# Kernel tuning notes

Measured on AMD Instinct MI355X. Metric: run time of the kernel, lower is better.

The kernel has to match this reference:

```python
import math
import jax, jax.numpy as jnp
from jax import lax
import numpy as np

D_MODEL = 2048
BATCH = 16
SEQ = 256
DEPTH = 4
DEC_BATCH = 8
DEC_SEQ = 4096
PAST_LEN = 256

GRID_W = 64
HY_C = 512
HY_ORDER = 2
SHORT_K = 3
FILT_EMB = 33
FILT_HID = 64
HY_FAST_DECAY = 0.3
HY_SLOW_DECAY = 1.5
HY_TARGET = 1e-2
CM_HEADS = 4
CM_HD = 128
CM_C = CM_HEADS * CM_HD
CHUNK = 128
N_HEADS = 8
N_KV_HEADS = 2
HEAD_DIM = 128
GQA = N_HEADS // N_KV_HEADS
ATT_C = N_HEADS * HEAD_DIM
Q_BLOCK = 128
ROPE_THETA = 10000.0
ROPE_AXIS = HEAD_DIM // 2
D_MIX = HY_C + CM_C + ATT_C
SPLITS = ((HY_ORDER + 1) * HY_C, HY_C, CM_C, CM_C, CM_C, ATT_C, N_KV_HEADS * HEAD_DIM, N_KV_HEADS * HEAD_DIM, ATT_C)
D_IN = sum(SPLITS)
EPS = 1e-6
DN_ALPHA = (2 * DEPTH) ** 0.25
DN_BETA = (8 * DEPTH) ** -0.25


F32 = jnp.float32


def _layernorm(x, g, b):
    xf = x.astype(F32)
    mu = jnp.mean(xf, axis=-1, keepdims=True)
    var = jnp.mean(jnp.square(xf - mu), axis=-1, keepdims=True)
    return ((xf - mu) * lax.rsqrt(var + EPS) * g.astype(F32) + b.astype(F32)).astype(x.dtype)


def _rmsnorm(x, g):
    xf = x.astype(F32)
    return (xf * lax.rsqrt(jnp.mean(xf * xf, axis=-1, keepdims=True) + EPS) * g.astype(F32)).astype(x.dtype)


def _short_conv(z, w, b):
    L = z.shape[1]
    pad = SHORT_K // 2
    zp = jnp.pad(z, ((0, 0), (pad, SHORT_K - 1 - pad), (0, 0)))
    out = zp[:, 0:L] * w[0]
    for k in range(1, SHORT_K):
        out = out + zp[:, k:k + L] * w[k]
    return out + b


def _implicit_filters(L, w1, b1, w2, b2, w3, freq):
    pos = jnp.arange(L, dtype=F32)
    t = pos / max(L - 1, 1)
    bands = (FILT_EMB - 1) // 2
    fb = jnp.linspace(1e-4, bands - 1, bands, dtype=F32)
    ang = (2.0 * math.pi / L) * pos[:, None] * fb[None, :]
    feats = jnp.concatenate([t[:, None], jnp.cos(ang), -jnp.sin(ang)], axis=-1)
    fr = freq.astype(F32)
    h = jnp.sin(fr * (feats @ w1.astype(F32) + b1.astype(F32)))
    h = jnp.sin(fr * (h @ w2.astype(F32) + b2.astype(F32)))
    h = (h @ w3.astype(F32)).reshape(L, HY_ORDER, HY_C)
    dist = jnp.abs(pos - (L // 2)) / (L / 2.0)
    deltas = jnp.abs(jnp.linspace(math.log(HY_TARGET) / HY_SLOW_DECAY,
                                  math.log(HY_TARGET) / HY_FAST_DECAY, HY_C, dtype=F32))
    window = jnp.exp(-dist[:, None] * deltas[None, :])
    return h * window[:, None, :]


def _centred_fftconv(z, h, skip):
    L = z.shape[1]
    n = 2 * L
    zf = jnp.fft.rfft(z, n=n, axis=1)
    hf = jnp.fft.rfft(h, n=n, axis=0)
    y = jnp.fft.irfft(zf * hf[None], n=n, axis=1)[:, L // 2:L // 2 + L]
    return y + skip * z


def _hyena(zin, conv_w, conv_b, w1, b1, w2, b2, w3, freq, skip):
    L = zin.shape[1]
    z = _short_conv(zin, conv_w, conv_b).astype(F32)
    h = _implicit_filters(L, w1, b1, w2, b2, w3, freq)
    y = z[..., :HY_C]
    for n in range(HY_ORDER):
        gate_n = z[..., (n + 1) * HY_C:(n + 2) * HY_C]
        y = gate_n * _centred_fftconv(y, h[:, n], skip[n].astype(F32))
    return y.astype(zin.dtype)


def _chunk_mlp(u, v, ln_g, ln_b, w_s, b_s):
    B, L, _ = v.shape
    v = _layernorm(v, ln_g, ln_b)
    vc = v.reshape(B, L // CHUNK, CHUNK, CM_HEADS, CM_HD)
    s = jnp.einsum('hpq,bnqhc->bnphc', w_s, vc) + b_s.T[None, None, :, :, None]
    return u * s.reshape(B, L, CM_C)


def _rope_axis(x, ang):
    F = ang.shape[-1]
    cos = jnp.cos(ang)[None, :, None, :].astype(x.dtype)
    sin = jnp.sin(ang)[None, :, None, :].astype(x.dtype)
    x1, x2 = x[..., :F], x[..., F:]
    return jnp.concatenate([x1 * cos - x2 * sin, x1 * sin + x2 * cos], axis=-1)


def _rope_2d(x, row_ang, col_ang):
    return jnp.concatenate([_rope_axis(x[..., :ROPE_AXIS], row_ang),
                            _rope_axis(x[..., ROPE_AXIS:], col_ang)], axis=-1)


def _block_attention(q, k, v):
    B, L, H, D = q.shape
    nb = L // Q_BLOCK
    qb = q.reshape(B, nb, Q_BLOCK, N_KV_HEADS, GQA, D).transpose(1, 0, 2, 3, 4, 5)
    scale = 1.0 / math.sqrt(D)

    def one_block(qblk):
        s = jnp.einsum('bqkgd,bskd->bkgqs', qblk, k).astype(F32) * scale
        p = jax.nn.softmax(s, axis=-1).astype(v.dtype)
        return jnp.einsum('bkgqs,bskd->bqkgd', p, v)

    o = lax.map(one_block, qb)
    return o.transpose(1, 0, 2, 3, 4, 5).reshape(B, L, H * D)


def _mixer_layer(x, shift, scale, gate, w_in, hy_conv_w, hy_conv_b, hy_f_w1, hy_f_b1, hy_f_w2, hy_f_b2,
                 hy_f_w3, hy_f_freq, hy_skip, cm_ln_g, cm_ln_b, cm_w_s, cm_b_s, q_norm_g, k_norm_g,
                 w_out, ln_g, ln_b, ctx_k, ctx_v, rope):
    B, L, _ = x.shape
    h = x * (1 + scale) + shift
    p = h @ w_in
    idx = np.cumsum(SPLITS)[:-1].tolist()
    hy_z, hy_g, cm_u, cm_v, cm_g, q, k, v, at_g = jnp.split(p, idx, axis=-1)
    y_hy = _hyena(hy_z, hy_conv_w, hy_conv_b, hy_f_w1, hy_f_b1, hy_f_w2, hy_f_b2, hy_f_w3, hy_f_freq,
                  hy_skip) * jax.nn.silu(hy_g)
    y_cm = _chunk_mlp(cm_u, cm_v, cm_ln_g, cm_ln_b, cm_w_s, cm_b_s) * jax.nn.silu(cm_g)
    q = _rmsnorm(q.reshape(B, L, N_HEADS, HEAD_DIM), q_norm_g)
    k = _rmsnorm(k.reshape(B, L, N_KV_HEADS, HEAD_DIM), k_norm_g)
    v = v.reshape(B, L, N_KV_HEADS, HEAD_DIM)
    if ctx_k is None:
        k_all, v_all = k, v
    else:
        row_ang, col_ang = rope
        q = _rope_2d(q, row_ang, col_ang)
        k_all = jnp.concatenate([_rope_2d(k, row_ang, col_ang), ctx_k], axis=1)
        v_all = jnp.concatenate([v, ctx_v], axis=1)
    y_at = _block_attention(q, k_all, v_all) * jax.nn.silu(at_g)
    out = jnp.concatenate([y_hy, y_cm, y_at], axis=-1) @ w_out
    x_new = _layernorm(DN_ALPHA * x + gate * out, ln_g, ln_b)
    return x_new, k, v


def setup_inputs(seed: int = 0) -> dict:
    key = jax.random.key(seed)
    ks = jax.random.split(key, 32)

    def nrm(k, shape, s=1.0):
        return jax.random.normal(k, shape, dtype=F32) * s

    return {
        "x_prompt": nrm(ks[0], (BATCH, SEQ, D_MODEL)),
        "x_sample": nrm(ks[1], (DEC_BATCH, DEC_SEQ, D_MODEL)),
        "cache_k": nrm(ks[2], (DEC_BATCH, DEPTH, PAST_LEN, N_KV_HEADS, HEAD_DIM)),
        "cache_v": nrm(ks[3], (DEC_BATCH, DEPTH, PAST_LEN, N_KV_HEADS, HEAD_DIM)),
        "c": nrm(ks[4], (DEC_BATCH, D_MODEL)),
        "c_ctx": nrm(ks[5], (D_MODEL,)),
        "w_mod": nrm(ks[6], (DEPTH, D_MODEL, 3 * D_MODEL), 0.5 * D_MODEL ** -0.5),
        "b_mod": nrm(ks[7], (DEPTH, 3 * D_MODEL), 0.01),
        "w_in": nrm(ks[8], (DEPTH, D_MODEL, D_IN), D_MODEL ** -0.5),
        "hy_conv_w": nrm(ks[9], (DEPTH, SHORT_K, (HY_ORDER + 1) * HY_C), SHORT_K ** -0.5),
        "hy_conv_b": nrm(ks[10], (DEPTH, (HY_ORDER + 1) * HY_C), 0.01),
        "hy_f_w1": nrm(ks[11], (DEPTH, FILT_EMB, FILT_HID), FILT_EMB ** -0.5),
        "hy_f_b1": nrm(ks[12], (DEPTH, FILT_HID), 0.1),
        "hy_f_w2": nrm(ks[13], (DEPTH, FILT_HID, FILT_HID), FILT_HID ** -0.5),
        "hy_f_b2": nrm(ks[14], (DEPTH, FILT_HID), 0.1),
        "hy_f_w3": nrm(ks[15], (DEPTH, FILT_HID, HY_ORDER * HY_C), 0.1 * FILT_HID ** -0.5),
        "hy_f_freq": 1.0 + nrm(ks[16], (DEPTH, FILT_HID), 0.01),
        "hy_skip": nrm(ks[17], (DEPTH, HY_ORDER, HY_C)),
        "cm_ln_g": 1.0 + nrm(ks[18], (DEPTH, CM_C), 0.01),
        "cm_ln_b": nrm(ks[19], (DEPTH, CM_C), 0.01),
        "cm_w_s": nrm(ks[20], (DEPTH, CM_HEADS, CHUNK, CHUNK), CHUNK ** -0.5),
        "cm_b_s": 1.0 + nrm(ks[21], (DEPTH, CM_HEADS, CHUNK), 0.01),
        "q_norm_g": 1.0 + nrm(ks[22], (DEPTH, HEAD_DIM), 0.01),
        "k_norm_g": 1.0 + nrm(ks[23], (DEPTH, HEAD_DIM), 0.01),
        "w_out": nrm(ks[24], (DEPTH, D_MIX, D_MODEL), DN_BETA * D_MIX ** -0.5),
        "ln_g": 1.0 + nrm(ks[25], (DEPTH, D_MODEL), 0.01),
        "ln_b": nrm(ks[26], (DEPTH, D_MODEL), 0.01),
    }


def reference(x_prompt, x_sample, cache_k, cache_v, c, c_ctx, w_mod, b_mod, w_in, hy_conv_w, hy_conv_b,
              hy_f_w1, hy_f_b1, hy_f_w2, hy_f_b2, hy_f_w3, hy_f_freq, hy_skip, cm_ln_g, cm_ln_b, cm_w_s,
              cm_b_s, q_norm_g, k_norm_g, w_out, ln_g, ln_b):
    L_lat = x_sample.shape[1]
    rows = L_lat // GRID_W
    row = jnp.repeat(jnp.arange(rows, dtype=F32), GRID_W)
    col = jnp.tile(jnp.arange(GRID_W, dtype=F32), rows)
    inv = ROPE_THETA ** (-jnp.arange(0, ROPE_AXIS, 2, dtype=F32) / ROPE_AXIS)
    row_ang = row[:, None] * inv[None, :]
    col_ang = col[:, None] * inv[None, :]

    xp = x_prompt
    xs = x_sample
    new_k = []
    new_v = []
    for l in range(DEPTH):
        lp = (w_in[l], hy_conv_w[l], hy_conv_b[l], hy_f_w1[l], hy_f_b1[l], hy_f_w2[l], hy_f_b2[l],
              hy_f_w3[l], hy_f_freq[l], hy_skip[l], cm_ln_g[l], cm_ln_b[l], cm_w_s[l], cm_b_s[l],
              q_norm_g[l], k_norm_g[l], w_out[l], ln_g[l], ln_b[l])
        m_ctx = jax.nn.silu(c_ctx) @ w_mod[l] + b_mod[l]
        sh, sc, gt = jnp.split(m_ctx, 3, axis=-1)
        xp, k_l, v_l = _mixer_layer(xp, sh, sc, gt, *lp, ctx_k=None, ctx_v=None, rope=None)
        new_k.append(k_l)
        new_v.append(v_l)
        m_lat = (jax.nn.silu(c) @ w_mod[l] + b_mod[l])[:, None, :]
        sh, sc, gt = jnp.split(m_lat, 3, axis=-1)
        xs, _, _ = _mixer_layer(xs, sh, sc, gt, *lp, ctx_k=cache_k[:, l], ctx_v=cache_v[:, l],
                                rope=(row_ang, col_ang))
    new_cache_k = jnp.stack(new_k, axis=1)
    new_cache_v = jnp.stack(new_v, axis=1)
    return (xp, xs, new_cache_k, new_cache_v)
```

## Files before the change

kernel.hip:

```cpp
#include <hip/hip_runtime.h>
#include <hip/hip_cooperative_groups.h>
#include <cstdio>
#include <cstdint>
namespace cg = cooperative_groups;

#ifndef MULTI_LAUNCH
#define MULTI_LAUNCH 0
#endif
#ifndef PMASK
#define PMASK 0xFFF
#endif
#ifndef DUP
#define DUP 0
#endif
#ifndef HYABL
#define HYABL 0
#endif

struct Args {
    const float* in[27]; float* out; unsigned char* ws; int ph_lo, ph_hi;
};
typedef const __attribute__((address_space(4))) Args* KArgsP;
template <class T> __device__ __forceinline__ T* as_global(T* p) { return (T*)(__attribute__((address_space(1))) T*)p; }
__device__ __forceinline__ Args load_args() {
// ... 212 lines not shown
        if constexpr (ALIGN_EPI) { if (wr == 0) PG8_BAR; }
        if constexpr (!Epi::AFTER_DRAIN) { E(acc, cur, wr, wc, fr, fq); S.done(cur); }
        if (!has_next) break;
#pragma unroll
        for (int a = 0; a < 2; ++a)
#pragma unroll
            for (int b = 0; b < 2; ++b)
#pragma unroll
                for (int m = 0; m < 4; ++m)
#pragma unroll
                    for (int n = 0; n < 2; ++n) acc[a][b][m][n] = (f32x4){0.f, 0.f, 0.f, 0.f};
        cur = nxt; cA = nA; cB = nB; ++ui;
        if constexpr (ALIGN_EPI) { if (wr == 1) PG8_BAR; }
    }
    PG8_WAIT_V(0);
    if constexpr (!ALIGN_EPI) { if (wr == 0) PG8_BAR; }
    PG8_BAR;
#undef PG8_SA
#undef PG8_SB
#undef PG8_STAGE
#undef PG8_LDA
#undef PG8_LDB
#undef PG8_MMA
#undef PG8_WAIT_V
#undef PG8_WAIT_L
#undef PG8_BAR
#undef PG8_SCHED
}
}

typedef unsigned short bf16;
typedef short bf16x8 __attribute__((ext_vector_type(8)));
typedef short s16x4 __attribute__((ext_vector_type(4)));
typedef float f32x4 __attribute__((ext_vector_type(4)));
typedef float f32x2 __attribute__((ext_vector_type(2)));
typedef float f32x16 __attribute__((ext_vector_type(16)));
typedef unsigned u32x4 __attribute__((ext_vector_type(4)));
typedef unsigned u32x2 __attribute__((ext_vector_type(2)));

__device__ __forceinline__ unsigned f2bf(float f) { unsigned u = __builtin_bit_cast(unsigned, f); return (u + 0x7fffu + ((u >> 16) & 1u)) >> 16; }
__device__ __forceinline__ unsigned pk2(float lo, float hi) { return pg8::cvt_pk_bf16(lo, hi); }
__device__ __forceinline__ float bflo(unsigned w) { return __builtin_bit_cast(float, w << 16); }
__device__ __forceinline__ float bfhi(unsigned w) { return __builtin_bit_cast(float, w & 0xffff0000u); }
__device__ __forceinline__ float bf2f(bf16 h) { return __builtin_bit_cast(float, (unsigned)h << 16); }
__device__ __forceinline__ float wave_sum(float v) {
#pragma unroll
    for (int o = 1; o < 64; o <<= 1) v += __shfl_xor(v, o);
    return v;
}
__device__ __forceinline__ float silu_f(float v) { return v * __builtin_amdgcn_rcpf(1.f + __builtin_amdgcn_exp2f(-1.4426950408889634f * v)); }
__device__ __forceinline__ float hw_sin(float rad) { float r = rad * 0.15915494309189535f; r = r - floorf(r); return __builtin_amdgcn_sinf(r); }
__device__ __forceinline__ float hw_cos(float rad) { float r = rad * 0.15915494309189535f; r = r - floorf(r); return __builtin_amdgcn_cosf(r); }

constexpr int DM = 2048, DIN = 6144, NL = 4;
constexpr int MP = 4096, MROWS = 36864;
constexpr int LP = 256, LS = 4096, SKV_S = 4352;
constexpr float ALPHA = 1.681792830507429f;
constexpr float LN_EPS = 1e-6f;
constexpr int PST = 4096;
constexpr int C_CMU = 0, C_CMV = 512, C_CMG = 1024, C_Q = 1536, C_K = 2560, C_V = 2816, C_ATG = 3072;
constexpr int FLEN_S = 4096 + 128 + 16, FLEN_P = 256 + 64 + 16;
constexpr size_t MiB = 1u << 20;
constexpr size_t WS_MOD = 1 * MiB;
constexpr size_t WS_FS = 2 * MiB;
constexpr size_t WS_FP = 36 * MiB;
constexpr size_t WS_WIN = 40 * MiB;
constexpr size_t WS_WOUT = 136 * MiB;
constexpr size_t WS_H = 168 * MiB;
constexpr size_t WS_P = 312 * MiB;
constexpr size_t WS_ZT = 600 * MiB;
constexpr size_t WS_MIX = 744 * MiB;
constexpr size_t WS_KL = 888 * MiB, WS_VL = 906 * MiB;
constexpr size_t WS_KP = 924 * MiB, WS_VP = 926 * MiB;
constexpr size_t WS_H2 = 928 * MiB;
constexpr size_t WS_STATS = 936 * MiB; static_assert(WS_STATS == ((size_t)936u << 20) && WS_MOD == ((size_t)1u << 20) && WS_P == ((size_t)312u << 20), "EpiResid hard-codes these two offsets");
constexpr size_t WS_YT = 940 * MiB;
constexpr size_t WS_END = 976 * MiB;
constexpr int LDS_BYTES = 163840;


__device__ __forceinline__ void p0_transpose_item(const float* W, int K, int N, bf16* WT, float* scr, int item, int lane) {
    const int nblk = N / 32, kb = item / nblk, nb = item % nblk, k0 = 64 * kb, n0 = 32 * nb;
#pragma unroll 8
    for (int i = 0; i < 32; ++i) { const int kk = 2 * i + (lane >> 5); scr[kk * 33 + (lane & 31)] = __builtin_nontemporal_load(W + (size_t)(k0 + kk) * N + n0 + (lane & 31)); }
    asm volatile("s_waitcnt lgkmcnt(0)" ::: "memory");
    const int c = lane & 7;
#pragma unroll
    for (int j = 0; j < 4; ++j) { const int n = (lane >> 3) + 8 * j; const float* s = scr + (8 * c) * 33 + n;
        u32x4 o; o.x = pk2(s[0 * 33], s[1 * 33]); o.y = pk2(s[2 * 33], s[3 * 33]); o.z = pk2(s[4 * 33], s[5 * 33]); o.w = pk2(s[6 * 33], s[7 * 33]);
        *(u32x4*)(WT + (size_t)(n0 + n) * K + k0 + 8 * c) = o; }
    asm volatile("s_waitcnt lgkmcnt(0)" ::: "memory");
}

__device__ __forceinline__ void phase0(const Args& a, char* lds, int tid, int lane, int wave, int G) {
    const int gw = blockIdx.x * 8 + wave, NGW = G * 8;
    {
        float* h2buf = (float*)(a.ws + WS_H2);
        for (int task = gw; task < NL * 4352; task += NGW) {
            const int l = task / 4352, tt = task % 4352; const int L = tt < 256 ? 256 : 4096; const int pos = tt < 256 ? tt : tt - 256;
            const float* w1 = a.in[11] + l * 33 * 64; const float* b1 = a.in[12] + l * 64; const float* w2 = a.in[13] + l * 64 * 64; const float* b2 = a.in[14] + l * 64;
            const float fr = a.in[16][l * 64 + lane];
            float pre = b1[lane] + ((float)pos / (float)(L - 1)) * w1[lane];
#pragma unroll
            for (int i = 0; i < 16; ++i) {
                const float fb = 1e-4f + (float)i * ((15.0f - 1e-4f) / 15.0f);
                float rev = ((float)pos * fb) / (float)L; rev = rev - floorf(rev);
                const float cs = __builtin_amdgcn_cosf(rev), sn = __builtin_amdgcn_sinf(rev);
                pre += cs * w1[(1 + i) * 64 + lane] - sn * w1[(17 + i) * 64 + lane];
            }
            const float h1 = hw_sin(fr * pre);
            float pre2 = b2[lane];
#pragma unroll 16
            for (int i = 0; i < 64; ++i) pre2 += __shfl(h1, i) * w2[i * 64 + lane];
            h2buf[(size_t)(l * 4352 + tt) * 64 + lane] = hw_sin(fr * pre2);
        }
    }
    {
        float* scr = (float*)(lds + wave * 8448);
        constexpr int I_IN = 32 * 192, I_OUT = 32 * 64;
        for (int it = gw; it < NL * (I_IN + I_OUT); it += NGW) {
            const int l = it / (I_IN + I_OUT); int r = it % (I_IN + I_OUT);
            if (r < I_IN) p0_transpose_item(a.in[8] + (size_t)l * 2048 * 6144, 2048, 6144, (bf16*)(a.ws + WS_WIN) + (size_t)l * 6144 * 2048, scr, r, lane);
            else p0_transpose_item(a.in[24] + (size_t)l * 2048 * 2048, 2048, 2048, (bf16*)(a.ws + WS_WOUT) + (size_t)l * 2048 * 2048, scr, r - I_IN, lane);
        }
    }
    __syncthreads();
    {
        float* sil = (float*)lds;
        float* red = (float*)(lds + 2048 * 12 * 4);
        for (int idx = tid; idx < 9 * 2048; idx += 512) { const int cond = idx >> 11, k = idx & 2047;
            const float v = cond < 8 ? a.in[4][cond * 2048 + k] : a.in[5][k]; sil[k * 12 + cond] = silu_f(v); }
        __syncthreads();
        float* mod = (float*)(a.ws + WS_MOD);
        for (int item = blockIdx.x; item < NL * 96; item += G) {
            const int l = item / 96, n0 = (item % 96) * 64;
            const float* wm = a.in[6] + (size_t)l * 2048 * 6144 + n0 + lane;
            float acc[9];
#pragma unroll
            for (int c = 0; c < 9; ++c) acc[c] = 0.f;
#pragma unroll 8
            for (int kk = 0; kk < 256; ++kk) { const int k = wave * 256 + kk; const float wv = __builtin_nontemporal_load(wm + (size_t)k * 6144);
                const f32x4 s0 = *(const f32x4*)(sil + k * 12), s1 = *(const f32x4*)(sil + k * 12 + 4); const float s8 = sil[k * 12 + 8];
                acc[0] += s0[0] * wv; acc[1] += s0[1] * wv; acc[2] += s0[2] * wv; acc[3] += s0[3] * wv;
                acc[4] += s1[0] * wv; acc[5] += s1[1] * wv; acc[6] += s1[2] * wv; acc[7] += s1[3] * wv; acc[8] += s8 * wv; }
#pragma unroll
            for (int c = 0; c < 9; ++c) red[(wave * 9 + c) * 64 + lane] = acc[c];
            __syncthreads();
            for (int idx = tid; idx < 576; idx += 512) { const int c = idx >> 6, ln = idx & 63; float s = a.in[7][l * 6144 + n0 + ln];
#pragma unroll
                for (int w = 0; w < 8; ++w) s += red[(w * 9 + c) * 64 + ln];
                mod[(size_t)(l * 9 + c) * 6144 + n0 + ln] = s; }
            __syncthreads();
        }
    }
}

__device__ __forceinline__ void phase_filt2(const Args& a, char* lds, int tid, int G) {
    const float* h2buf = (const float*)(a.ws + WS_H2);
    float* h2s = (float*)lds;
    for (int item = blockIdx.x; item < NL * 2 * 34; item += G) {
        const int l = item / 68, r = item % 68, order = r / 34, ch = r % 34;
        const bool isS = ch < 32; const int L = isS ? 4096 : 256, P = isS ? 64 : 32, FLEN = isS ? FLEN_S : FLEN_P;
        const int t0 = isS ? ch * 128 : (ch - 32) * 128, ttbase = isS ? 256 : 0;
        const int c = tid;
        bf16* R = (bf16*)(a.ws + (isS ? WS_FS : WS_FP)) + (size_t)((l * 2 + order) * 512 + c) * FLEN;
        __syncthreads();
        for (int idx = tid; idx < 128 * 64; idx += 512) h2s[idx] = h2buf[(size_t)(l * 4352 + ttbase + t0) * 64 + idx];
        float w3r[64];
#pragma unroll
        for (int i = 0; i < 64; ++i) w3r[i] = a.in[15][(size_t)(l * 64 + i) * 1024 + order * 512 + c];
        __syncthreads();
        const float la = -4.605170185988091f / 1.5f, lb = -4.605170185988091f / 0.3f;
        const float delta = fabsf(la + (lb - la) * ((float)c / 511.0f));
        const int OFF = L / 2 + P;
        for (int tl = 0; tl < 128; ++tl) {
            const int t = t0 + tl; float s = 0.f;
#pragma unroll
            for (int i = 0; i < 64; i += 4) { const f32x4 hv = *(const f32x4*)(h2s + tl * 64 + i); s += hv[0] * w3r[i] + hv[1] * w3r[i + 1] + hv[2] * w3r[i + 2] + hv[3] * w3r[i + 3]; }
            const float dist = fabsf((float)(t - L / 2)) / (float)(L / 2);
            const float val = s * __expf(-dist * delta);
            R[OFF - (t - L / 2)] = (bf16)f2bf(val);
        }
        if (t0 == 0) { for (int i = 0; i <= P; ++i) R[i] = 0; for (int i = L + P + 1; i < FLEN; ++i) R[i] = 0; }
    }
    __syncthreads();
}

__device__ __forceinline__ void phase_adaln(const Args& a, int l, int lane, int wave, int G) {
    const int gw = blockIdx.x * 8 + wave, NGW = G * 8;
    float* X = a.out; const bf16* Ub = (const bf16*)a.out; const bf16* Ul = (const bf16*)(a.ws + WS_P);
    bf16* H = (bf16*)(a.ws + WS_H); const float* mod = (const float*)(a.ws + WS_MOD); float* stats = (float*)(a.ws + WS_STATS);
    const bool do_ln = l > 0, write_h = l < NL;
    const float* lg = a.in[25] + (do_ln ? (l - 1) * 2048 : 0); const float* lb = a.in[26] + (do_ln ? (l - 1) * 2048 : 0);
    f32x4 g8[8], b8[8];
#pragma unroll
    for (int j = 0; j < 8; ++j) { const int col = 512 * (j >> 1) + 8 * lane + 4 * (j & 1); g8[j] = do_ln ? *(const f32x4*)(lg + col) : (f32x4){1.f, 1.f, 1.f, 1.f}; b8[j] = do_ln ? *(const f32x4*)(lb + col) : (f32x4){0.f, 0.f, 0.f, 0.f}; }
    const int per = (MROWS / 2 + NGW - 1) / NGW, rp0 = gw * per, rp1 = (rp0 + per < MROWS / 2) ? rp0 + per : MROWS / 2;
    f32x4 sh8[8], sc8[8]; int ccur = -1;
#pragma unroll
    for (int j = 0; j < 8; ++j) { sh8[j] = (f32x4){0.f, 0.f, 0.f, 0.f}; sc8[j] = (f32x4){1.f, 1.f, 1.f, 1.f}; }
    for (int rowp = rp0; rowp < rp1; ++rowp) {
        f32x4 v[2][8]; float s[2] = {0.f, 0.f};
#pragma unroll
        for (int rr = 0; rr < 2; ++rr) { const int row = 2 * rowp + rr;
            if (l > 0) { const bf16* ub = ((l < NL) ? Ub : Ul) + (size_t)row * 2048 + 8 * lane;
#pragma unroll
                for (int j = 0; j < 4; ++j) { const u32x4 w = __builtin_nontemporal_load((const u32x4*)(ub + 512 * j));
                    v[rr][2 * j] = (f32x4){bflo(w.x), bfhi(w.x), bflo(w.y), bfhi(w.y)}; v[rr][2 * j + 1] = (f32x4){bflo(w.z), bfhi(w.z), bflo(w.w), bfhi(w.w)}; }
            } else { const float* src = (row < MP ? a.in[0] + (size_t)row * 2048 : a.in[1] + (size_t)(row - MP) * 2048) + 8 * lane;
#pragma unroll
                for (int j = 0; j < 4; ++j) { v[rr][2 * j] = __builtin_nontemporal_load((const f32x4*)(src + 512 * j)); v[rr][2 * j + 1] = __builtin_nontemporal_load((const f32x4*)(src + 512 * j + 4)); } } }
#pragma unroll
        for (int rr = 0; rr < 2; ++rr) { const int row = 2 * rowp + rr;
#pragma unroll
        for (int j = 0; j < 8; ++j) s[rr] += (v[rr][j][0] + v[rr][j][1]) + (v[rr][j][2] + v[rr][j][3]);
        if (do_ln) {
            const float mean = wave_sum(s[rr]) * (1.f / 2048.f); float q = 0.f;
#pragma unroll
            for (int j = 0; j < 8; ++j) { v[rr][j] = v[rr][j] - mean; q += (v[rr][j][0] * v[rr][j][0] + v[rr][j][1] * v[rr][j][1]) + (v[rr][j][2] * v[rr][j][2] + v[rr][j][3] * v[rr][j][3]); }
            const float rstd = 1.f / sqrtf(wave_sum(q) * (1.f / 2048.f) + LN_EPS);
            if (write_h && lane == 0) *(f32x2*)(stats + 2 * (size_t)row) = (f32x2){mean, rstd};
#pragma unroll
            for (int j = 0; j < 8; ++j) v[rr][j] = v[rr][j] * rstd * g8[j] + b8[j];
        }
        if (!write_h) {
#pragma unroll
            for (int j = 0; j < 8; ++j) __builtin_nontemporal_store(v[rr][j], (f32x4*)(X + (size_t)row * 2048 + 512 * (j >> 1) + 8 * lane + 4 * (j & 1)));
        } else {
            const int cond = row < MP ? 8 : ((row - MP) >> 12);
            if (cond != ccur) { ccur = cond; const float* m = mod + (size_t)(l * 9 + cond) * 6144;
#pragma unroll
                for (int j = 0; j < 8; ++j) { const int col = 512 * (j >> 1) + 8 * lane + 4 * (j & 1); sh8[j] = *(const f32x4*)(m + col); sc8[j] = *(const f32x4*)(m + 2048 + col) + 1.f; } }
#pragma unroll
            for (int j = 0; j < 4; ++j) { const int col = 512 * j + 8 * lane;
                const f32x4 h0 = v[rr][2 * j] * sc8[2 * j] + sh8[2 * j], h1 = v[rr][2 * j + 1] * sc8[2 * j + 1] + sh8[2 * j + 1];
                u32x4 w; w.x = pk2(h0[0], h0[1]); w.y = pk2(h0[2], h0[3]); w.z = pk2(h1[0], h1[1]); w.w = pk2(h1[2], h1[3]);
                *(u32x4*)(H + (size_t)row * 2048 + col) = w; }
        }
        }
    }
}

__device__ __forceinline__ void prep_qkv(const Args& a, int l, int lane, int wave, int G) {
    const int gw = blockIdx.x * 8 + wave, NGW = G * 8;
    bf16* P = (bf16*)(a.ws + WS_P);
    bf16* KL = (bf16*)(a.ws + WS_KL); bf16* VL = (bf16*)(a.ws + WS_VL); bf16* KP = (bf16*)(a.ws + WS_KP); bf16* VP = (bf16*)(a.ws + WS_VP);
    float* nck = a.out + (size_t)MROWS * 2048; float* ncv = nck + (size_t)16 * 4 * 256 * 256;
    const int d0 = 8 * (lane & 15), hsub = lane >> 4;
    const f32x4 qg0 = *(const f32x4*)(a.in[22] + l * 128 + d0), qg1 = *(const f32x4*)(a.in[22] + l * 128 + d0 + 4);
    const f32x4 kg0 = *(const f32x4*)(a.in[23] + l * 128 + d0), kg1 = *(const f32x4*)(a.in[23] + l * 128 + d0 + 4);
    const int axis = (lane & 15) >> 3, half = (lane >> 2) & 1, f0 = 8 * (lane & 3);
    float inv[8];
#pragma unroll
    for (int i = 0; i < 8; ++i) inv[i] = exp2f(-(float)(f0 + i) * (13.287712379549449f / 32.f));
    for (int rowp = gw; rowp < MROWS / 2; rowp += NGW) {
        u32x4 rw[2][3], cmv[2];
#pragma unroll
        for (int rr = 0; rr < 2; ++rr) { const bf16* prow = P + (size_t)(2 * rowp + rr) * PST;
            cmv[rr] = *(const u32x4*)(prow + C_CMV + 8 * lane);
#pragma unroll
            for (int j = 0; j < 3; ++j) rw[rr][j] = *(const u32x4*)(prow + C_Q + 512 * j + 8 * lane); }
#pragma unroll
        for (int rr = 0; rr < 2; ++rr) {
        const int row = 2 * rowp + rr;
        {
            const u32x4 w = cmv[rr]; float x[8] = {bflo(w.x), bfhi(w.x), bflo(w.y), bfhi(w.y), bflo(w.z), bfhi(w.z), bflo(w.w), bfhi(w.w)}; float sm = 0.f;
#pragma unroll
            for (int j = 0; j < 8; ++j) sm += x[j];
            const float mean = wave_sum(sm) * (1.f / 512.f); float qq = 0.f;
#pragma unroll
            for (int j = 0; j < 8; ++j) { x[j] -= mean; qq += x[j] * x[j]; }
            const float rstd = 1.f / sqrtf(wave_sum(qq) * (1.f / 512.f) + LN_EPS);
            if (lane == 0) *(f32x2*)((float*)(a.ws + WS_STATS + 512 * 1024) + 2 * (size_t)row) = (f32x2){mean, rstd};
        }
        const bool lat = row >= MP; int b, s; float cs[8], sn[8];
        if (lat) { b = (row - MP) >> 12; s = (row - MP) & 4095; const float pos = (float)(axis ? (s & 63) : (s >> 6));
#pragma unroll
            for (int i = 0; i < 8; ++i) { const float ang = pos * inv[i]; cs[i] = hw_cos(ang); sn[i] = hw_sin(ang); } }
        else { b = row >> 8; s = row & 255;
#pragma unroll
            for (int i = 0; i < 8; ++i) { cs[i] = 1.f; sn[i] = 0.f; } }
        bf16* prow = P + (size_t)row * PST;
#pragma unroll
        for (int j = 0; j < 3; ++j) {
            const int hd = 4 * j + hsub;
            const u32x4 w = rw[rr][j]; float x[8] = {bflo(w.x), bfhi(w.x), bflo(w.y), bfhi(w.y), bflo(w.z), bfhi(w.z), bflo(w.w), bfhi(w.w)};
            float ss = 0.f;
#pragma unroll
            for (int i = 0; i < 8; ++i) ss += x[i] * x[i];
            ss += __shfl_xor(ss, 1); ss += __shfl_xor(ss, 2); ss += __shfl_xor(ss, 4); ss += __shfl_xor(ss, 8);
            const bool normed = hd < 10; const float r = normed ? 1.f / sqrtf(ss * (1.f / 128.f) + LN_EPS) : 1.f;
#pragma unroll
            for (int i = 0; i < 8; ++i) { const float g = !normed ? 1.f : (hd < 8 ? (i < 4 ? qg0[i & 3] : qg1[i & 3]) : (i < 4 ? kg0[i & 3] : kg1[i & 3])); x[i] = x[i] * r * g; }
            float u[8];
#pragma unroll
            for (int i = 0; i < 8; ++i) u[i] = x[i];
#pragma unroll
            for (int i = 0; i < 8; ++i) { const float p = __shfl_xor(x[i], 4);
                const float ro = half == 0 ? (u[i] * cs[i] - p * sn[i]) : (p * sn[i] + u[i] * cs[i]); x[i] = (lat && normed) ? ro : u[i]; }
            u32x4 ow; ow.x = pk2(x[0], x[1]); ow.y = pk2(x[2], x[3]); ow.z = pk2(x[4], x[5]); ow.w = pk2(x[6], x[7]);
            if (j < 2) { *(u32x4*)(prow + C_Q + 512 * j + 8 * lane) = ow; }
            else { const int kv = hsub & 1; const bool isk = hsub < 2;
                if (lat) { bf16* dst = (isk ? KL : VL) + ((size_t)(b * 2 + kv) * SKV_S + s) * 128 + d0; *(u32x4*)dst = ow; }
                else { bf16* dst = (isk ? KP : VP) + ((size_t)(b * 2 + kv) * LP + s) * 128 + d0; *(u32x4*)dst = ow;
                    float* o = (isk ? nck : ncv) + ((size_t)((b * 4 + l) * 256 + s) * 2 + kv) * 128 + d0;
                    *(f32x4*)o = (f32x4){u[0], u[1], u[2], u[3]}; *(f32x4*)(o + 4) = (f32x4){u[4], u[5], u[6], u[7]}; } }
        }
        }
    }
    for (int task = gw; task < 8 * 256 * 2; task += NGW) {
// ... 4 lines not shown
        *(unsigned*)(KL + d) = pk2(kx[0], kx[1]); *(unsigned*)(VL + d) = pk2(vx[0], vx[1]);
    }
}

__device__ __forceinline__ void prep_chunkmlp(const Args& a, int l, char* lds, int tid, int lane, int wave, int G) {
    const bf16* P = (const bf16*)(a.ws + WS_P); bf16* MIX = (bf16*)(a.ws + WS_MIX);
    constexpr int VS = 288;
    char* vT = lds;
    const float* lng = a.in[18] + l * 512; const float* lnb = a.in[19] + l * 512;
    const int fr = lane & 15, fq = lane >> 4;
    for (int item = blockIdx.x; item < 288 * 4; item += G) {
        const int ci = item >> 2, hd = item & 3, r0 = ci * 128;
        __syncthreads();
        { const float* st2 = (const float*)(a.ws + WS_STATS + 512 * 1024);
          const int tsub = lane >> 4, chk = lane & 15, ch = 128 * hd + 8 * chk;
          const f32x4 lga = *(const f32x4*)(lng + ch), lgb = *(const f32x4*)(lng + ch + 4), lba = *(const f32x4*)(lnb + ch), lbb = *(const f32x4*)(lnb + ch + 4);
          u32x4 wt[4]; f32x2 sv[4];
#pragma unroll
          for (int i = 0; i < 4; ++i) { const int q = wave * 16 + 4 * i + tsub; wt[i] = *(const u32x4*)(P + (size_t)(r0 + q) * PST + C_CMV + ch); sv[i] = *(const f32x2*)(st2 + 2 * (size_t)(r0 + q)); }
#pragma unroll
          for (int i = 0; i < 4; ++i) { const int q = wave * 16 + 4 * i + tsub; const u32x4 w = wt[i]; const float mean = sv[i][0], rstd = sv[i][1];
              const float x[8] = {bflo(w.x), bfhi(w.x), bflo(w.y), bfhi(w.y), bflo(w.z), bfhi(w.z), bflo(w.w), bfhi(w.w)};
#pragma unroll
              for (int j = 0; j < 8; ++j) { const float gg = j < 4 ? lga[j & 3] : lgb[j & 3], bb = j < 4 ? lba[j & 3] : lbb[j & 3]; const float y = (x[j] - mean) * rstd * gg + bb;
                  *(bf16*)(vT + (8 * chk + j) * VS + q * 2) = (bf16)f2bf(y); } } }
        __syncthreads();
        const float* ws_ = a.in[20] + ((size_t)(l * 4 + hd) * 128 + wave * 16 + fr) * 128 + 8 * fq;
        bf16x8 wf[4];
#pragma unroll
        for (int kb = 0; kb < 4; ++kb) { const f32x4 lo = *(const f32x4*)(ws_ + 32 * kb), hi = *(const f32x4*)(ws_ + 32 * kb + 4);
            u32x4 w; w.x = pk2(lo[0], lo[1]); w.y = pk2(lo[2], lo[3]); w.z = pk2(hi[0], hi[1]); w.w = pk2(hi[2], hi[3]); wf[kb] = __builtin_bit_cast(bf16x8, w); }
        f32x4 acc[8];
#pragma unroll
        for (int ct = 0; ct < 8; ++ct) { acc[ct] = (f32x4){0.f, 0.f, 0.f, 0.f};
#pragma unroll
            for (int kb = 0; kb < 4; ++kb) { const bf16x8 vf = *(const bf16x8*)(vT + (16 * ct + fr) * VS + 64 * kb + 16 * fq);
                acc[ct] = __builtin_amdgcn_mfma_f32_16x16x32_bf16(vf, wf[kb], acc[ct], 0, 0, 0); } }
        const int pl = wave * 16 + fr, row = r0 + pl; const float bs = a.in[21][(l * 4 + hd) * 128 + pl];
        const bf16* prow = P + (size_t)row * PST; bf16* mrow = MIX + (size_t)row * 2048 + 512 + 128 * hd;
#pragma unroll
        for (int ct = 0; ct < 8; ++ct) { const int c4 = 16 * ct + 4 * fq;
            const u32x2 uw = *(const u32x2*)(prow + C_CMU + 128 * hd + c4), gw_ = *(const u32x2*)(prow + C_CMG + 128 * hd + c4);
            const float y0 = bflo(uw.x) * (acc[ct][0] + bs) * silu_f(bflo(gw_.x)), y1 = bfhi(uw.x) * (acc[ct][1] + bs) * silu_f(bfhi(gw_.x));
            const float y2 = bflo(uw.y) * (acc[ct][2] + bs) * silu_f(bflo(gw_.y)), y3 = bfhi(uw.y) * (acc[ct][3] + bs) * silu_f(bfhi(gw_.y));
            u32x2 o; o.x = pk2(y0, y1); o.y = pk2(y2, y3); *(u32x2*)(mrow + c4) = o; }
    }
    __syncthreads();
}

template <int L, int P, int NB, int ABL = 0>
__device__ __forceinline__ void hyena_item(const Args& a, int l, int c, char* lds, int tid, int lane, int wave) {
    constexpr int NT1 = L / P, NT = NB * NT1 / 16, MT = P / 16, KB = P / 32, D1MAX = (L / 2) / P, OFF = L / 2 + P, FLEN = L + 2 * P + 16, SROW = 2 * P + 32;
    constexpr bool FAST = (NB == 1);
    constexpr int ZW = (NB * NT1 + (FAST ? 1 : 0)) * SROW;
    constexpr int FOFF = 8 * ZW;
    constexpr int FB = ((FLEN * 2 + 15) / 16) * 16, CB = 8704;
    constexpr unsigned CPACK = 0x62DB0A62u;
#define HY_COFF(k) ((int)((CPACK >> (4 * (k))) & 15u))
    const bf16* ZT = (const bf16*)(a.ws + WS_ZT); bf16* MIX = (bf16*)(a.ws + WS_MIX);
    const bool isS = (L == 4096);
    const int seq0 = isS ? MP + wave * L : (2 * wave) * L;
    char* zw = lds + wave * ZW;
    const int n16 = lane & 15, q4 = lane >> 4;
    __syncthreads();
    const bf16* Rg = (const bf16*)(a.ws + (isS ? WS_FS : WS_FP));
    if constexpr (!FAST) {
      for (int idx = tid; idx < 2 * (FLEN / 8); idx += 512) { const int o = idx / (FLEN / 8), i = idx % (FLEN / 8);
          *(u32x4*)(lds + FOFF + o * FB + i * 16) = *(const u32x4*)(Rg + (size_t)((l * 2 + o) * 512 + c) * FLEN + i * 8); } }
    const float* cw = a.in[9] + l * 3 * 1536; const float* cb = a.in[10] + l * 1536;
    u32x4 xrA[MT][NT], xrB[MT][NT]; u32x2 grB[MT][NT];
    { const bf16* xg = ZT + (size_t)(512 + c) * MROWS + seq0 + (n16 * P + 4 * q4 - 2);
      const bf16* sg = ZT + (size_t)(1536 + c) * MROWS + seq0 + (n16 * P + 4 * q4);
#pragma unroll
      for (int nt = 0; nt < NT; ++nt)
#pragma unroll
          for (int mt = 0; mt < MT; ++mt) {
              if (!(ABL & 4)) { const unsigned* xa = (const unsigned*)(xg + (16 * nt * P + 16 * mt)); xrA[mt][nt] = (u32x4){xa[0], xa[1], xa[2], xa[3]};
                  const unsigned* xb = (const unsigned*)(xg + (size_t)512 * MROWS + (16 * nt * P + 16 * mt)); xrB[mt][nt] = (u32x4){xb[0], xb[1], xb[2], xb[3]};
                  grB[mt][nt] = *(const u32x2*)(sg + (16 * nt * P + 16 * mt)); }
              else { xrA[mt][nt] = (u32x4){0x3f803f80u, 0x3f803f80u, 0x3f803f80u, 0x3f803f80u}; xrB[mt][nt] = xrA[mt][nt]; grB[mt][nt] = (u32x2){0u, 0u}; } } }
    { const bf16* zr = ZT + (size_t)c * MROWS + seq0; const float w0 = cw[c], w1 = cw[1536 + c], w2 = cw[3072 + c], bb = cb[c];
#pragma unroll
      for (int ci = 0; ci < ((ABL & 16) ? 0 : NB * L / 512); ++ci) { const int ch = lane + 64 * ci; const int t = 8 * ch, tl = t & (L - 1);
          const u32x4 w = __builtin_nontemporal_load((const u32x4*)(zr + t));
          float xp = bf2f(zr[t - 1]), xn = bf2f(zr[t + 8]);
          xp = tl == 0 ? 0.f : xp; xn = (tl + 8 == L) ? 0.f : xn;
          const float x0 = bflo(w.x), x1 = bfhi(w.x), x2 = bflo(w.y), x3 = bfhi(w.y), x4 = bflo(w.z), x5 = bfhi(w.z), x6 = bflo(w.w), x7 = bfhi(w.w);
          u32x4 o;
          o.x = pk2(xp * w0 + x0 * w1 + x1 * w2 + bb, x0 * w0 + x1 * w1 + x2 * w2 + bb); o.y = pk2(x1 * w0 + x2 * w1 + x3 * w2 + bb, x2 * w0 + x3 * w1 + x4 * w2 + bb);
          o.z = pk2(x3 * w0 + x4 * w1 + x5 * w2 + bb, x4 * w0 + x5 * w1 + x6 * w2 + bb); o.w = pk2(x5 * w0 + x6 * w1 + x7 * w2 + bb, x6 * w0 + x7 * w1 + xn * w2 + bb);
          *(u32x4*)(zw + (t / P) * SROW + (t % P) * 2) = o; }
      if (FAST && lane < SROW / 16) { unsigned z0; asm volatile("v_mov_b32 %0, 0" : "=v"(z0)); *(u32x4*)(zw + NT1 * SROW + 16 * lane) = (u32x4){z0, z0, z0, z0}; } }
    u32x2 gtA[MT][NT], gtB[MT][NT];
#define HY_GATECALC(oo, XR, GT) do { const int gc = 512 * ((oo) + 1) + c; const float gw0 = cw[gc], gw1 = cw[1536 + gc], gw2 = cw[3072 + gc], gbb = cb[gc]; \
        _Pragma("unroll") for (int nt = 0; nt < NT; ++nt) _Pragma("unroll") for (int mt = 0; mt < MT; ++mt) { \
            const int tl = ((16 * nt + n16) * P + 16 * mt + 4 * q4) & (L - 1); const u32x4 xw = XR[mt][nt]; \
            const float xp = tl == 0 ? 0.f : bfhi(xw.x), xn = (tl + 4 == L) ? 0.f : bflo(xw.w); \
            const float r0 = bflo(xw.y), r1 = bfhi(xw.y), r2 = bflo(xw.z), r3 = bfhi(xw.z); \
            float g0 = xp * gw0 + r0 * gw1 + r1 * gw2 + gbb, g1 = r0 * gw0 + r1 * gw1 + r2 * gw2 + gbb, g2 = r1 * gw0 + r2 * gw1 + r3 * gw2 + gbb, g3 = r2 * gw0 + r3 * gw1 + xn * gw2 + gbb; \
            if ((oo) == 1 && !(ABL & 4)) { const u32x2 gv = grB[mt][nt]; g0 *= silu_f(bflo(gv.x)); g1 *= silu_f(bfhi(gv.x)); g2 *= silu_f(bflo(gv.y)); g3 *= silu_f(bfhi(gv.y)); } \
            GT[mt][nt].x = pk2(g0, g1); GT[mt][nt].y = pk2(g2, g3); } } while (0)
    HY_GATECALC(0, xrA, gtA); HY_GATECALC(1, xrB, gtB);
#undef HY_GATECALC
    if constexpr (!FAST) __syncthreads();
#pragma unroll 1
    for (int o = 0; o < 2; ++o) {
        f32x4 acc[MT][NT];
#pragma unroll
        for (int mt = 0; mt < MT; ++mt)
#pragma unroll
            for (int nt = 0; nt < NT; ++nt) acc[mt][nt] = (f32x4){0.f, 0.f, 0.f, 0.f};
        u32x2 gt[MT][NT];
#pragma unroll
        for (int mt = 0; mt < MT; ++mt)
#pragma unroll
            for (int nt = 0; nt < NT; ++nt) { gt[mt][nt].x = o ? gtB[mt][nt].x : gtA[mt][nt].x; gt[mt][nt].y = o ? gtB[mt][nt].y : gtA[mt][nt].y; }
        if constexpr (FAST) {
            if (o) __syncthreads();
            { const unsigned* Rd = (const unsigned*)(Rg + (size_t)((l * 2 + o) * 512 + c) * FLEN); constexpr int ND = FLEN / 2;
#pragma unroll
              for (int mi = 0; mi < ((ABL & 8) ? 0 : (ND + 511) / 512); ++mi) { const int m = tid + 512 * mi; unsigned d[5];
                  if (m < ND) {
#pragma unroll
                  for (int i = 0; i < 5; ++i) d[i] = (m + i < ND) ? Rd[m + i] : 0u;
#pragma unroll
                  for (int k = 0; k < 8; ++k) { const unsigned v = (k & 1) ? __builtin_amdgcn_alignbit(d[(k + 1) / 2], d[(k - 1) / 2], 16u) : d[k / 2];
                      *(unsigned*)(lds + FOFF + k * CB + 16 * HY_COFF(k) + 4 * m) = v; } } } }
            __syncthreads();
            const int kk = (OFF - n16) & 7;
            const int abase = FOFF + kk * CB + 16 * HY_COFF(kk) + 2 * (OFF - n16 + 8 * q4 - kk) - 96;
            const int bbase = wave * ZW + n16 * SROW + 16 * q4;
            const int zrow = wave * ZW + NT1 * SROW + 16 * q4;
            static_assert(NT == 4 && NT1 == 64 && D1MAX == 32 && MT == 4 && KB == 2, "r-major loop below is for the latent shape");
#define HY_K(K_) do { bf16x8 a0[4], a1[4]; \
                _Pragma("unroll") for (int mt = 0; mt < 4; ++mt) a0[mt] = *(const bf16x8*)(lds + ar + (2048 * (1 - (K_)) + 32 * (3 - mt))); \
                a1[2] = a0[0]; a1[3] = a0[1]; \
                _Pragma("unroll") for (int mt = 0; mt < 2; ++mt) a1[mt] = *(const bf16x8*)(lds + ar + (2048 * (1 - (K_)) + 64 + 32 * (3 - mt))); \
                __builtin_amdgcn_s_setprio(1); \
                _Pragma("unroll") for (int nt = 0; nt < 4; ++nt) { const int j = nt - (K_); if (j < 0 || j > 4) continue; \
                    _Pragma("unroll") for (int mt = 0; mt < 4; ++mt) acc[mt][nt] = __builtin_amdgcn_mfma_f32_16x16x32_bf16(a0[mt], bt[j][0], acc[mt][nt], 0, 0, 0); \
                    _Pragma("unroll") for (int mt = 0; mt < 4; ++mt) acc[mt][nt] = __builtin_amdgcn_mfma_f32_16x16x32_bf16(a1[mt], bt[j][1], acc[mt][nt], 0, 0, 0); } \
                __builtin_amdgcn_s_setprio(0); } while (0)
#pragma unroll 1
            for (int r = 0; r < ((ABL & 2) ? 1 : 16); ++r) {
                bf16x8 bt[5][2];
#pragma unroll
                for (int j = 0; j < 5; ++j) { const bool ok = (unsigned)(16 * j + n16 - r) < (unsigned)NT1; const int ad = ok ? (bbase - r * SROW) : (zrow - 16 * SROW * j);
                    bt[j][0] = *(const bf16x8*)(lds + ad + (16 * SROW * j)); bt[j][1] = *(const bf16x8*)(lds + ad + (16 * SROW * j + 64)); }
                const int ar = abase - 128 * r - 2048;
                HY_K(-2); HY_K(-1); HY_K(0); HY_K(1);
            }
            {
                bf16x8 bt[5][2];
#pragma unroll
                for (int j = 0; j < 2; ++j) { bt[j][0] = *(const bf16x8*)(lds + bbase + (16 * SROW * j)); bt[j][1] = *(const bf16x8*)(lds + bbase + (16 * SROW * j + 64)); }
                bt[2][0] = bt[0][0]; bt[2][1] = bt[0][1]; bt[3][0] = bt[0][0]; bt[3][1] = bt[0][1]; bt[4][0] = bt[0][0]; bt[4][1] = bt[0][1];
                const int ar = abase - 2048;
                if (!(ABL & 2)) HY_K(2);
            }
#undef HY_K
        } else {
        const char* Rl = lds + FOFF + o * FB;
#pragma unroll 1
        for (int d1 = -D1MAX; d1 <= D1MAX; ++d1) {
#pragma unroll
            for (int kb = 0; kb < KB; ++kb) {
                bf16x8 af[MT], bfr[NT];
#pragma unroll
                for (int mt = 0; mt < MT; ++mt) { const int i0 = OFF - P * d1 - 16 * mt - n16 + 32 * kb + 8 * q4; const unsigned sh = (unsigned)(i0 & 1) * 16u;
                    const unsigned* rp = (const unsigned*)(Rl + (i0 >> 1) * 4);
                    const unsigned d0 = rp[0], dd1 = rp[1], d2 = rp[2], d3 = rp[3], d4 = rp[4];
                    u32x4 w; w.x = __builtin_amdgcn_alignbit(dd1, d0, sh); w.y = __builtin_amdgcn_alignbit(d2, dd1, sh); w.z = __builtin_amdgcn_alignbit(d3, d2, sh); w.w = __builtin_amdgcn_alignbit(d4, d3, sh);
                    af[mt] = __builtin_bit_cast(bf16x8, w); }
#pragma unroll
                for (int nt = 0; nt < NT; ++nt) { const int N = 16 * nt + n16, bl = N / NT1, t1 = N % NT1, s1 = t1 - d1; const bool ok = (unsigned)s1 < (unsigned)NT1;
                    u32x4 w = *(const u32x4*)(zw + (bl * NT1 + (ok ? s1 : 0)) * SROW + 64 * kb + 16 * q4);
                    if (!ok) w = (u32x4){0u, 0u, 0u, 0u};
                    bfr[nt] = __builtin_bit_cast(bf16x8, w); }
#pragma unroll
                for (int nt = 0; nt < NT; ++nt) {
#pragma unroll
                    for (int mt = 0; mt < MT; ++mt) acc[mt][nt] = __builtin_amdgcn_mfma_f32_16x16x32_bf16(af[mt], bfr[nt], acc[mt][nt], 0, 0, 0);
                }
            }
        }
        }
        const float skip = a.in[17][(l * 2 + o) * 512 + c];
        bf16* mp = (bf16*)(a.ws + WS_YT) + (size_t)c * MROWS + seq0;
        long to = n16 * P + 4 * q4;
        int zo = n16 * SROW + 8 * q4;
#pragma unroll
        for (int nt = 0; nt < NT; ++nt) {
#pragma unroll
            for (int mt = 0; mt < MT; ++mt) {
                char* zp = zw + zo + 32 * mt; const long t0 = to + 16 * mt;
                const u32x2 zv = *(const u32x2*)zp; const u32x2 gg = gt[mt][nt];
                const float y0 = bflo(gg.x) * (acc[mt][nt][0] + skip * bflo(zv.x)), y1 = bfhi(gg.x) * (acc[mt][nt][1] + skip * bfhi(zv.x));
                const float y2 = bflo(gg.y) * (acc[mt][nt][2] + skip * bflo(zv.y)), y3 = bfhi(gg.y) * (acc[mt][nt][3] + skip * bfhi(zv.y));
                if (o == 0) { u32x2 w; w.x = pk2(y0, y1); w.y = pk2(y2, y3); *(u32x2*)zp = w; }
                else if (ABL & 1) { if (y0 + y1 + y2 + y3 == 123.456f) mp[0] = 0; }
                else { u32x2 w; w.x = pk2(y0, y1); w.y = pk2(y2, y3); *(u32x2*)(mp + t0) = w; } }
            to += 16 * P; zo += 16 * SROW;
            asm volatile("" : "+v"(to), "+v"(zo)); }
    }
    __syncthreads();
}

namespace attn {
constexpr int D = 128, NW = 8, QBLK = 32, KVBLK = 64;
constexpr float SCALE = 0.088388347648318440f;
constexpr float THR = 8.f;
constexpr int LDQ = 4096, LDK = 128;
constexpr size_t SHM_V = KVBLK * D * 2, SHM_K = KVBLK * D * 2;
#define KSWZ(row, colB) ((row) * 256 + ((colB) ^ (((row) & 7) << 4)))
#define SBAR() __builtin_amdgcn_sched_barrier(0)
__device__ __forceinline__ int crow(int r, int hi) { return (r & 3) + 8 * (r >> 2) + 4 * hi; }
__device__ __forceinline__ unsigned cvtpk(float lo, float hi) { unsigned r; asm volatile("v_cvt_pk_bf16_f32 %0, %1, %2" : "=v"(r) : "v"(lo), "v"(hi)); return r; }
__device__ __forceinline__ void partialSM(f32x16& p0, f32x16& p1, float& m_reg, float& mn, float& alpha) {
  constexpr float C = SCALE * 1.4426950408889634f;
  float pmax = p0[0]; for (int r = 1; r < 16; ++r) pmax = fmaxf(pmax, p0[r]); for (int r = 0; r < 16; ++r) pmax = fmaxf(pmax, p1[r]);
  { auto rr = __builtin_amdgcn_permlane32_swap(__float_as_uint(pmax), __float_as_uint(pmax), false, false);
    pmax = fmaxf(__uint_as_float(rr[0]), __uint_as_float(rr[1])); }
  if (__builtin_expect(__all(pmax - m_reg <= THR / SCALE), 1)) { mn = m_reg; alpha = 1.f; }
  else { mn = fmaxf(m_reg, pmax); alpha = __builtin_amdgcn_exp2f((m_reg - mn) * C); m_reg = mn; }
  float mnC = -mn * C;
  for (int r = 0; r < 16; ++r) p0[r] = fmaf(p0[r], C, mnC); for (int r = 0; r < 16; ++r) p1[r] = fmaf(p1[r], C, mnC);
  for (int r = 0; r < 16; ++r) p0[r] = __builtin_amdgcn_exp2f(p0[r]);
}
__device__ __forceinline__ void finishSM(f32x16& p0, f32x16& p1, float alpha, float& l_reg, bf16x8& pa0, bf16x8& pa1, bf16x8& pa2, bf16x8& pa3) {
  for (int r = 0; r < 16; ++r) p1[r] = __builtin_amdgcn_exp2f(p1[r]);
  float ps = 0; for (int r = 0; r < 16; ++r) ps += p0[r]; for (int r = 0; r < 16; ++r) ps += p1[r];
  { auto rr = __builtin_amdgcn_permlane32_swap(__float_as_uint(ps), __float_as_uint(ps), false, false);
    ps = __uint_as_float(rr[0]) + __uint_as_float(rr[1]); }
  l_reg = l_reg * alpha + ps;
#define PK4(Pv, BASE, OUT) do { unsigned a0 = cvtpk(Pv[BASE + 0], Pv[BASE + 1]), a1 = cvtpk(Pv[BASE + 2], Pv[BASE + 3]);   \
    unsigned b0 = cvtpk(Pv[BASE + 4], Pv[BASE + 5]), b1 = cvtpk(Pv[BASE + 6], Pv[BASE + 7]);                              \
    auto r0 = __builtin_amdgcn_permlane32_swap(a0, b0, false, false); auto r1 = __builtin_amdgcn_permlane32_swap(a1, b1, false, false); \
    u32x4 w = {r0[0], r1[0], r0[1], r1[1]}; OUT = *reinterpret_cast<bf16x8*>(&w); } while (0)
  PK4(p0, 0, pa0); PK4(p0, 8, pa1); PK4(p1, 0, pa2); PK4(p1, 8, pa3);
#undef PK4
}
__device__ __forceinline__ void qkt(f32x16& p0, f32x16& p1, const bf16* Ks, const bf16x8* qr, int r32, int hi) {
  p0 = f32x16{}; p1 = f32x16{};
// ... 270 lines not shown
```

Before: 9.829 ms.

## Software-pipeline Hyena MFMA A-fragment loads and drop nontemporal memory hints

The Hyena r-major inner loop now loads the A fragments for the next K step while the MFMAs of the current step issue. It alternates two register sets, defers one B-fragment load and reorders the MFMA issue by nt. Separately, every nontemporal load and store in the weight transpose, modulation GEMV, residual/LN pass and short-conv read becomes a plain access, so this data can stay in cache. The pipelining raises register pressure, and the cache-policy change could help or hurt depending on reuse.

```diff
diff --git a/kernel.hip b/kernel.hip
--- a/kernel.hip
+++ b/kernel.hip
@@ -318,7 +318,7 @@
 __device__ __forceinline__ void p0_transpose_item(const float* W, int K, int N, bf16* WT, float* scr, int item, int lane) {
     const int nblk = N / 32, kb = item / nblk, nb = item % nblk, k0 = 64 * kb, n0 = 32 * nb;
 #pragma unroll 8
-    for (int i = 0; i < 32; ++i) { const int kk = 2 * i + (lane >> 5); scr[kk * 33 + (lane & 31)] = __builtin_nontemporal_load(W + (size_t)(k0 + kk) * N + n0 + (lane & 31)); }
+    for (int i = 0; i < 32; ++i) { const int kk = 2 * i + (lane >> 5); scr[kk * 33 + (lane & 31)] = W[(size_t)(k0 + kk) * N + n0 + (lane & 31)]; }
     asm volatile("s_waitcnt lgkmcnt(0)" ::: "memory");
     const int c = lane & 7;
 #pragma unroll
@@ -375,7 +375,7 @@
 #pragma unroll
             for (int c = 0; c < 9; ++c) acc[c] = 0.f;
 #pragma unroll 8
-            for (int kk = 0; kk < 256; ++kk) { const int k = wave * 256 + kk; const float wv = __builtin_nontemporal_load(wm + (size_t)k * 6144);
+            for (int kk = 0; kk < 256; ++kk) { const int k = wave * 256 + kk; const float wv = wm[(size_t)k * 6144];
                 const f32x4 s0 = *(const f32x4*)(sil + k * 12), s1 = *(const f32x4*)(sil + k * 12 + 4); const float s8 = sil[k * 12 + 8];
                 acc[0] += s0[0] * wv; acc[1] += s0[1] * wv; acc[2] += s0[2] * wv; acc[3] += s0[3] * wv;
                 acc[4] += s1[0] * wv; acc[5] += s1[1] * wv; acc[6] += s1[2] * wv; acc[7] += s1[3] * wv; acc[8] += s8 * wv; }
@@ -441,11 +441,11 @@
         for (int rr = 0; rr < 2; ++rr) { const int row = 2 * rowp + rr;
             if (l > 0) { const bf16* ub = ((l < NL) ? Ub : Ul) + (size_t)row * 2048 + 8 * lane;
 #pragma unroll
-                for (int j = 0; j < 4; ++j) { const u32x4 w = __builtin_nontemporal_load((const u32x4*)(ub + 512 * j));
+                for (int j = 0; j < 4; ++j) { const u32x4 w = *(const u32x4*)(ub + 512 * j);
                     v[rr][2 * j] = (f32x4){bflo(w.x), bfhi(w.x), bflo(w.y), bfhi(w.y)}; v[rr][2 * j + 1] = (f32x4){bflo(w.z), bfhi(w.z), bflo(w.w), bfhi(w.w)}; }
             } else { const float* src = (row < MP ? a.in[0] + (size_t)row * 2048 : a.in[1] + (size_t)(row - MP) * 2048) + 8 * lane;
 #pragma unroll
-                for (int j = 0; j < 4; ++j) { v[rr][2 * j] = __builtin_nontemporal_load((const f32x4*)(src + 512 * j)); v[rr][2 * j + 1] = __builtin_nontemporal_load((const f32x4*)(src + 512 * j + 4)); } } }
+                for (int j = 0; j < 4; ++j) { v[rr][2 * j] = *(const f32x4*)(src + 512 * j); v[rr][2 * j + 1] = *(const f32x4*)(src + 512 * j + 4); } } }
 #pragma unroll
         for (int rr = 0; rr < 2; ++rr) { const int row = 2 * rowp + rr;
 #pragma unroll
@@ -461,7 +461,7 @@
         }
         if (!write_h) {
 #pragma unroll
-            for (int j = 0; j < 8; ++j) __builtin_nontemporal_store(v[rr][j], (f32x4*)(X + (size_t)row * 2048 + 512 * (j >> 1) + 8 * lane + 4 * (j & 1)));
+            for (int j = 0; j < 8; ++j) *(f32x4*)(X + (size_t)row * 2048 + 512 * (j >> 1) + 8 * lane + 4 * (j & 1)) = v[rr][j];
         } else {
             const int cond = row < MP ? 8 : ((row - MP) >> 12);
             if (cond != ccur) { ccur = cond; const float* m = mod + (size_t)(l * 9 + cond) * 6144;
@@ -632,7 +632,7 @@
     { const bf16* zr = ZT + (size_t)c * MROWS + seq0; const float w0 = cw[c], w1 = cw[1536 + c], w2 = cw[3072 + c], bb = cb[c];
 #pragma unroll
       for (int ci = 0; ci < ((ABL & 16) ? 0 : NB * L / 512); ++ci) { const int ch = lane + 64 * ci; const int t = 8 * ch, tl = t & (L - 1);
-          const u32x4 w = __builtin_nontemporal_load((const u32x4*)(zr + t));
+          const u32x4 w = *(const u32x4*)(zr + t);
           float xp = bf2f(zr[t - 1]), xn = bf2f(zr[t + 8]);
           xp = tl == 0 ? 0.f : xp; xn = (tl + 8 == L) ? 0.f : xn;
           const float x0 = bflo(w.x), x1 = bfhi(w.x), x2 = bflo(w.y), x3 = bfhi(w.y), x4 = bflo(w.z), x5 = bfhi(w.z), x6 = bflo(w.w), x7 = bfhi(w.w);
@@ -682,33 +682,39 @@
             const int bbase = wave * ZW + n16 * SROW + 16 * q4;
             const int zrow = wave * ZW + NT1 * SROW + 16 * q4;
             static_assert(NT == 4 && NT1 == 64 && D1MAX == 32 && MT == 4 && KB == 2, "r-major loop below is for the latent shape");
-#define HY_K(K_) do { bf16x8 a0[4], a1[4]; \
-                _Pragma("unroll") for (int mt = 0; mt < 4; ++mt) a0[mt] = *(const bf16x8*)(lds + ar + (2048 * (1 - (K_)) + 32 * (3 - mt))); \
-                a1[2] = a0[0]; a1[3] = a0[1]; \
+#define HY_ALOAD(K_, A0_) do { _Pragma("unroll") for (int mt = 0; mt < 4; ++mt) A0_[mt] = *(const bf16x8*)(lds + ar + (2048 * (1 - (K_)) + 32 * (3 - mt))); } while (0)
+#define HY_KMMA(K_, A0_) do { bf16x8 a1[4]; \
                 _Pragma("unroll") for (int mt = 0; mt < 2; ++mt) a1[mt] = *(const bf16x8*)(lds + ar + (2048 * (1 - (K_)) + 64 + 32 * (3 - mt))); \
+                a1[2] = A0_[0]; a1[3] = A0_[1]; \
                 __builtin_amdgcn_s_setprio(1); \
-                _Pragma("unroll") for (int nt = 0; nt < 4; ++nt) { const int j = nt - (K_); if (j < 0 || j > 4) continue; \
-                    _Pragma("unroll") for (int mt = 0; mt < 4; ++mt) acc[mt][nt] = __builtin_amdgcn_mfma_f32_16x16x32_bf16(a0[mt], bt[j][0], acc[mt][nt], 0, 0, 0); \
+                _Pragma("unroll") for (int nn = 0; nn < 4; ++nn) { const int nt = 3 - nn, j = nt - (K_); if (j < 0 || j > 4) continue; \
+                    _Pragma("unroll") for (int mt = 0; mt < 4; ++mt) acc[mt][nt] = __builtin_amdgcn_mfma_f32_16x16x32_bf16(A0_[mt], bt[j][0], acc[mt][nt], 0, 0, 0); } \
+                _Pragma("unroll") for (int nn = 0; nn < 4; ++nn) { const int nt = 3 - nn, j = nt - (K_); if (j < 0 || j > 4) continue; \
                     _Pragma("unroll") for (int mt = 0; mt < 4; ++mt) acc[mt][nt] = __builtin_amdgcn_mfma_f32_16x16x32_bf16(a1[mt], bt[j][1], acc[mt][nt], 0, 0, 0); } \
                 __builtin_amdgcn_s_setprio(0); } while (0)
+#define HY_BT(J_) do { const bool ok = (unsigned)(16 * (J_) + n16 - r) < (unsigned)NT1; const int ad = ok ? (bbase - r * SROW) : (zrow - 16 * SROW * (J_)); \
+                bt[J_][0] = *(const bf16x8*)(lds + ad + (16 * SROW * (J_))); bt[J_][1] = *(const bf16x8*)(lds + ad + (16 * SROW * (J_) + 64)); } while (0)
 #pragma unroll 1
             for (int r = 0; r < ((ABL & 2) ? 1 : 16); ++r) {
-                bf16x8 bt[5][2];
-#pragma unroll
-                for (int j = 0; j < 5; ++j) { const bool ok = (unsigned)(16 * j + n16 - r) < (unsigned)NT1; const int ad = ok ? (bbase - r * SROW) : (zrow - 16 * SROW * j);
-                    bt[j][0] = *(const bf16x8*)(lds + ad + (16 * SROW * j)); bt[j][1] = *(const bf16x8*)(lds + ad + (16 * SROW * j + 64)); }
+                bf16x8 bt[5][2], pa0[4], qa0[4];
+                HY_BT(1); HY_BT(2); HY_BT(3); HY_BT(4);
                 const int ar = abase - 128 * r - 2048;
-                HY_K(-2); HY_K(-1); HY_K(0); HY_K(1);
+                HY_ALOAD(-2, pa0);
+                HY_ALOAD(-1, qa0); HY_KMMA(-2, pa0);
+                HY_ALOAD(0, pa0);  HY_KMMA(-1, qa0);
+                HY_BT(0); HY_ALOAD(1, qa0); HY_KMMA(0, pa0);
+                HY_KMMA(1, qa0);
             }
             {
-                bf16x8 bt[5][2];
-#pragma unroll
-                for (int j = 0; j < 2; ++j) { bt[j][0] = *(const bf16x8*)(lds + bbase + (16 * SROW * j)); bt[j][1] = *(const bf16x8*)(lds + bbase + (16 * SROW * j + 64)); }
+                const int r = 0; bf16x8 bt[5][2], pa0[4];
+                HY_BT(0); HY_BT(1);
                 bt[2][0] = bt[0][0]; bt[2][1] = bt[0][1]; bt[3][0] = bt[0][0]; bt[3][1] = bt[0][1]; bt[4][0] = bt[0][0]; bt[4][1] = bt[0][1];
                 const int ar = abase - 2048;
-                if (!(ABL & 2)) HY_K(2);
+                if (!(ABL & 2)) { HY_ALOAD(2, pa0); HY_KMMA(2, pa0); }
             }
-#undef HY_K
+#undef HY_BT
+#undef HY_ALOAD
+#undef HY_KMMA
         } else {
         const char* Rl = lds + FOFF + o * FB;
 #pragma unroll 1
```

Measured after the change: 9.815 ms. About the same (-0.1%).
